# Kernel tuning notes

Hardware: AMD Instinct MI355X
Metric: run time of the kernel (lower is better)

The kernel has to match this reference:

```python
import math
import jax, jax.numpy as jnp
from jax import lax

D_MODEL = 2048
BATCH = 8
SEQ = 2048
DEPTH = 2
DEC_BATCH = 16
DEC_SEQ = 16
PAST_LEN = 2048

CHUNK = 64
QBLOCK = 128
PLE_DIM = 256
MIX_WIDTH = D_MODEL
ATTN_WIDTH = MIX_WIDTH // 2
SSM_WIDTH = MIX_WIDTH - ATTN_WIDTH
HEAD_DIM = 128
N_HEADS = ATTN_WIDTH // HEAD_DIM
SSM_GROUP = 16
N_SSM_GROUPS = SSM_WIDTH // SSM_GROUP
SSM_STATE = 64
D_FF = ((8 * D_MODEL + 3 * 256 - 1) // (3 * 256)) * 256
IN_COLS = 3 * ATTN_WIDTH + N_HEADS + SSM_WIDTH
EPS = 1e-6
NEG_INF = -1e30


def rms_norm(x, g):
    xf = x.astype(jnp.float32)
    y = xf * lax.rsqrt(jnp.mean(xf * xf, axis=-1, keepdims=True) + EPS)
    return (y * g.astype(jnp.float32)).astype(x.dtype)


def fox_attend(q, k, v, cq, ck, pos_q, pos_k):
    s = jnp.einsum('bqhd,bkhd->bhqk', q, k, preferred_element_type=jnp.float32) * (HEAD_DIM ** -0.5)
    bias = cq.astype(jnp.float32).transpose(0, 2, 1)[..., :, None] - ck.astype(jnp.float32).transpose(0, 2, 1)[..., None, :]
    s = jnp.where(pos_k[None, :] <= pos_q[:, None], s + bias, NEG_INF)
    p = jax.nn.softmax(s, axis=-1)
    return jnp.einsum('bhqk,bkhd->bqhd', p.astype(v.dtype), v)


def fox_prompt(q, k, v, c):
    b, t, h, d = q.shape
    nb = t // QBLOCK
    pos = jnp.arange(t)
    qb = q.reshape(b, nb, QBLOCK, h, d).transpose(1, 0, 2, 3, 4)
    cb = c.reshape(b, nb, QBLOCK, h).transpose(1, 0, 2, 3)
    pb = pos.reshape(nb, QBLOCK)

    def one_block(args):
        qi, ci, pi = args
        return fox_attend(qi, k, v, ci, c, pi, pos)

    out = lax.map(one_block, (qb, cb, pb))
    return out.transpose(1, 0, 2, 3, 4).reshape(b, t, h * d)


def s5_mixer(u, x0_re, x0_im, a_re, a_im, log_dt, b_re, b_im, c_re, c_im, d_skip, w_glu, b_glu):
    f32 = jnp.float32
    bsz, t, _ = u.shape
    ug = u.astype(f32).reshape(bsz, t, N_SSM_GROUPS, SSM_GROUP)
    ar, ai = a_re.astype(f32), a_im.astype(f32)
    dt = jnp.exp(log_dt.astype(f32))[:, None]
    mag = jnp.exp(ar * dt)
    ang = ai * dt
    abar_re, abar_im = mag * jnp.cos(ang), mag * jnp.sin(ang)
    den = ar * ar + ai * ai
    nr, ni = abar_re - 1.0, abar_im
    coef_re = (nr * ar + ni * ai) / den
    coef_im = (ni * ar - nr * ai) / den
    br, bi = b_re.astype(f32), b_im.astype(f32)
    bbar_re = coef_re[..., None] * br - coef_im[..., None] * bi
    bbar_im = coef_re[..., None] * bi + coef_im[..., None] * br
    bu_re = jnp.einsum('gpc,btgc->btgp', bbar_re, ug)
    bu_im = jnp.einsum('gpc,btgc->btgp', bbar_im, ug)
    x0r, x0i = x0_re.astype(f32), x0_im.astype(f32)
    bu_re = bu_re.at[:, 0].add(abar_re * x0r - abar_im * x0i)
    bu_im = bu_im.at[:, 0].add(abar_re * x0i + abar_im * x0r)
    a_r = jnp.broadcast_to(abar_re, bu_re.shape)
    a_i = jnp.broadcast_to(abar_im, bu_re.shape)

    def combine(e1, e2):
        a1r, a1i, b1r, b1i = e1
        a2r, a2i, b2r, b2i = e2
        return (a2r * a1r - a2i * a1i,
                a2r * a1i + a2i * a1r,
                a2r * b1r - a2i * b1i + b2r,
                a2r * b1i + a2i * b1r + b2i)

    _, _, xr, xi = lax.associative_scan(combine, (a_r, a_i, bu_re, bu_im), axis=1)
    y = (jnp.einsum('gcp,btgp->btgc', c_re.astype(f32), xr)
         - jnp.einsum('gcp,btgp->btgc', c_im.astype(f32), xi)
         + d_skip.astype(f32).reshape(N_SSM_GROUPS, SSM_GROUP) * ug)
    g = jax.nn.gelu(y.reshape(bsz, t, SSM_WIDTH))
    out = g * jax.nn.sigmoid(g @ w_glu.astype(f32) + b_glu.astype(f32))
    return out.astype(u.dtype), xr[:, -1], xi[:, -1]


def trunk_layer(x, p_i, k_past, v_past, logf_past, s_re, s_im,
                g_mix, w_in, b_f, g_q, g_k, a_re, a_im, log_dt, b_re, b_im, c_re, c_im,
                d_skip, w_glu, b_glu, g_attn_out, g_ssm_out, w_out, g_ffn, w_gate, w_up,
                w_down, g_ple, w_ple_gate, w_ple_proj):
    bsz, t, _ = x.shape
    a = rms_norm(x, g_mix)
    proj = a @ w_in
    q = proj[..., :ATTN_WIDTH].reshape(bsz, t, N_HEADS, HEAD_DIM)
    k = proj[..., ATTN_WIDTH:2 * ATTN_WIDTH].reshape(bsz, t, N_HEADS, HEAD_DIM)
    v = proj[..., 2 * ATTN_WIDTH:3 * ATTN_WIDTH].reshape(bsz, t, N_HEADS, HEAD_DIM)
    f_logit = proj[..., 3 * ATTN_WIDTH:3 * ATTN_WIDTH + N_HEADS]
    u = proj[..., 3 * ATTN_WIDTH + N_HEADS:]
    q = rms_norm(q, g_q)
    k = rms_norm(k, g_k)
    logf = jax.nn.log_sigmoid((f_logit + b_f).astype(jnp.float32))
    if k_past is None:
        c = jnp.cumsum(logf, axis=1)
        attn = fox_prompt(q, k, v, c)
    else:
        past = k_past.shape[1]
        k_all = jnp.concatenate([k_past.astype(k.dtype), k], axis=1)
        v_all = jnp.concatenate([v_past.astype(v.dtype), v], axis=1)
        c_all = jnp.cumsum(jnp.concatenate([logf_past.astype(jnp.float32), logf], axis=1), axis=1)
        pos_k = jnp.arange(past + t)
        pos_q = past + jnp.arange(t)
        attn = fox_attend(q, k_all, v_all, c_all[:, past:], c_all, pos_q, pos_k).reshape(bsz, t, ATTN_WIDTH)
    ssm, s_re_new, s_im_new = s5_mixer(u, s_re, s_im, a_re, a_im, log_dt, b_re, b_im,
                                       c_re, c_im, d_skip, w_glu, b_glu)
    merged = jnp.concatenate([rms_norm(attn, g_attn_out), rms_norm(ssm, g_ssm_out)], axis=-1)
    h = x + merged @ w_out
    f = rms_norm(h, g_ffn)
    h = h + (jax.nn.silu(f @ w_gate) * (f @ w_up)) @ w_down
    gate = jax.nn.sigmoid(rms_norm(h, g_ple) @ w_ple_gate)
    h = h + gate * (p_i @ w_ple_proj)
    return h, k, v, logf, s_re_new, s_im_new


def setup_inputs(seed: int = 0) -> dict:
    key = jax.random.key(seed)
    ks = iter(jax.random.split(key, 48))
    f32 = jnp.float32

    def nrm(shape, scale):
        return scale * jax.random.normal(next(ks), shape, f32)

    def gain(shape):
        return 1.0 + nrm(shape, 0.02)

    L, G, P = DEPTH, N_SSM_GROUPS, SSM_STATE
    return {
        'x_prompt': nrm((BATCH, SEQ, D_MODEL), 1.0),
        'x_sample': nrm((DEC_BATCH, DEC_SEQ, D_MODEL), 1.0),
        'cache_k': nrm((L, DEC_BATCH, PAST_LEN, N_HEADS, HEAD_DIM), 1.0),
        'cache_v': nrm((L, DEC_BATCH, PAST_LEN, N_HEADS, HEAD_DIM), 1.0),
        'cache_logf': jax.nn.log_sigmoid(3.0 + nrm((L, DEC_BATCH, PAST_LEN, N_HEADS), 1.0)),
        'state_ssm_re': nrm((L, DEC_BATCH, G, P), 0.1),
        'state_ssm_im': nrm((L, DEC_BATCH, G, P), 0.1),
        'p_prompt': nrm((L, BATCH, SEQ, PLE_DIM), 1.0),
        'p_sample': nrm((L, DEC_BATCH, DEC_SEQ, PLE_DIM), 1.0),
        'g_mix': gain((L, D_MODEL)),
        'w_in': nrm((L, D_MODEL, IN_COLS), D_MODEL ** -0.5),
        'b_f': 3.0 + nrm((L, N_HEADS), 0.5),
        'g_q': gain((L, HEAD_DIM)),
        'g_k': gain((L, HEAD_DIM)),
        'a_re': -0.5 + nrm((L, G, P), 0.01),
        'a_im': math.pi * jnp.arange(P, dtype=f32)[None, None, :] + nrm((L, G, P), 0.01),
        'log_dt': jax.random.uniform(next(ks), (L, G), f32, math.log(1e-3), math.log(1e-1)),
        'b_re': nrm((L, G, P, SSM_GROUP), (2 * SSM_GROUP) ** -0.5),
        'b_im': nrm((L, G, P, SSM_GROUP), (2 * SSM_GROUP) ** -0.5),
        'c_re': nrm((L, G, SSM_GROUP, P), (2 * P) ** -0.5),
        'c_im': nrm((L, G, SSM_GROUP, P), (2 * P) ** -0.5),
        'd_skip': nrm((L, SSM_WIDTH), 1.0),
        'w_glu': nrm((L, SSM_WIDTH, SSM_WIDTH), SSM_WIDTH ** -0.5),
        'b_glu': nrm((L, SSM_WIDTH), 0.02),
        'g_attn_out': gain((L, ATTN_WIDTH)),
        'g_ssm_out': gain((L, SSM_WIDTH)),
        'w_out': nrm((L, MIX_WIDTH, D_MODEL), MIX_WIDTH ** -0.5),
        'g_ffn': gain((L, D_MODEL)),
        'w_gate': nrm((L, D_MODEL, D_FF), D_MODEL ** -0.5),
        'w_up': nrm((L, D_MODEL, D_FF), D_MODEL ** -0.5),
        'w_down': nrm((L, D_FF, D_MODEL), D_FF ** -0.5),
        'g_ple': gain((L, D_MODEL)),
        'w_ple_gate': nrm((L, D_MODEL, D_MODEL), D_MODEL ** -0.5),
        'w_ple_proj': nrm((L, PLE_DIM, D_MODEL), PLE_DIM ** -0.5),
    }


def reference(x_prompt, x_sample, cache_k, cache_v, cache_logf, state_ssm_re, state_ssm_im,
              p_prompt, p_sample, g_mix, w_in, b_f, g_q, g_k, a_re, a_im, log_dt, b_re, b_im,
              c_re, c_im, d_skip, w_glu, b_glu, g_attn_out, g_ssm_out, w_out, g_ffn, w_gate,
              w_up, w_down, g_ple, w_ple_gate, w_ple_proj):
    assert x_sample.shape[1] <= CHUNK
    zero_state = jnp.zeros((x_prompt.shape[0], N_SSM_GROUPS, SSM_STATE), jnp.float32)
    hp, hs = x_prompt, x_sample
    kp, vp, fp, srp, sip = [], [], [], [], []
    ksm, vsm, fsm, srs, sis = [], [], [], [], []
    for i in range(DEPTH):
        w = (g_mix[i], w_in[i], b_f[i], g_q[i], g_k[i], a_re[i], a_im[i], log_dt[i], b_re[i],
             b_im[i], c_re[i], c_im[i], d_skip[i], w_glu[i], b_glu[i], g_attn_out[i],
             g_ssm_out[i], w_out[i], g_ffn[i], w_gate[i], w_up[i], w_down[i], g_ple[i],
             w_ple_gate[i], w_ple_proj[i])
        hp, k1, v1, f1, r1, m1 = trunk_layer(hp, p_prompt[i], None, None, None,
                                             zero_state, zero_state, *w)
        hs, k2, v2, f2, r2, m2 = trunk_layer(hs, p_sample[i], cache_k[i], cache_v[i], cache_logf[i],
                                             state_ssm_re[i], state_ssm_im[i], *w)
        kp.append(k1); vp.append(v1); fp.append(f1); srp.append(r1); sip.append(m1)
        ksm.append(k2); vsm.append(v2); fsm.append(f2); srs.append(r2); sis.append(m2)
    y_prompt, y_sample = hp, hs
    k_prompt, v_prompt, logf_prompt = jnp.stack(kp), jnp.stack(vp), jnp.stack(fp)
    ssm_re_prompt, ssm_im_prompt = jnp.stack(srp), jnp.stack(sip)
    k_sample, v_sample, logf_sample = jnp.stack(ksm), jnp.stack(vsm), jnp.stack(fsm)
    ssm_re_sample, ssm_im_sample = jnp.stack(srs), jnp.stack(sis)
    return (y_prompt, y_sample, k_prompt, v_prompt, logf_prompt, ssm_re_prompt, ssm_im_prompt,
            k_sample, v_sample, logf_sample, ssm_re_sample, ssm_im_sample)
```

## Files before the change

### kernel.hip

```cpp
#include <hip/hip_runtime.h>
#include <cstdio>
#include <cstdint>

#define LAS __attribute__((address_space(3)))
#define GAS __attribute__((address_space(1)))
typedef unsigned short bf16;
typedef short bf16x8 __attribute__((ext_vector_type(8)));
typedef short s16x4 __attribute__((ext_vector_type(4)));
typedef float f32x4 __attribute__((ext_vector_type(4)));
typedef float f32x2 __attribute__((ext_vector_type(2)));
typedef float f32x16 __attribute__((ext_vector_type(16)));
typedef unsigned u32x4 __attribute__((ext_vector_type(4)));
typedef unsigned u32x2 __attribute__((ext_vector_type(2)));

constexpr int D = 2048, MP = 16384, MS = 256, MT = MP + MS, NH = 8, HD = 128, AW = 1024, SW = 1024, NG = 64, NP = 64, DFF = 5632, PLE = 256, INC = 4104;
constexpr int NL = 2, PAST = 2048, SEQ = 2048, DSEQ = 16, NBAT = 8, DBAT = 16, NGU = 2 * DFF;
constexpr float EPS = 1e-6f;
constexpr float QSCALE = 0.08838834764831845f * 1.4426950408889634f;
constexpr float LOG2E = 1.4426950408889634f;
constexpr int SS = 64;

constexpr size_t O_YP = 0, O_YS = O_YP + (size_t)MP * D, O_KP = O_YS + (size_t)MS * D, O_VP = O_KP + (size_t)NL * MP * AW, O_LFP = O_VP + (size_t)NL * MP * AW,
                 O_SRP = O_LFP + (size_t)NL * MP * NH, O_SIP = O_SRP + (size_t)NL * NBAT * NG * NP, O_KS = O_SIP + (size_t)NL * NBAT * NG * NP, O_VS = O_KS + (size_t)NL * MS * AW,
                 O_LFS = O_VS + (size_t)NL * MS * AW, O_SRS = O_LFS + (size_t)NL * MS * NH, O_SIS = O_SRS + (size_t)NL * DBAT * NG * NP, O_END = O_SIS + (size_t)NL * DBAT * NG * NP;
// ... 490 lines not shown
        __builtin_amdgcn_s_sleep(1);
        if ((++sp & 255u) == 0u) { if (xb_ld(&bar[XB_TMO])) break; if (sp > XB_SPIN_CAP) { atomicAdd(&bar[XB_TMO], 1u); break; } }
    }
    nloc = mine > 0u ? mine : 1u; nx = cnt > 0u ? cnt : 1u;
}

__device__ __forceinline__ void xcd_barrier(const XcdBarrier& b) {
    asm volatile("s_waitcnt vmcnt(0)" ::: "memory");
    __syncthreads();
    if (threadIdx.x == 0) {
        unsigned* bar = b.bar;
        __builtin_amdgcn_s_waitcnt(0);
        unsigned nloc = b.st[0], nx = b.st[1];
        if (nloc == 0u) { xcd_barrier_complete(bar, b.x, nloc, nx); b.st[0] = nloc; b.st[1] = nx; }
        const unsigned old = xb_add(&bar[XB_XSUB(b.x)], 1u);
        const unsigned gen = old / nloc;
        if (old + 1u == (gen + 1u) * nloc) {
            __builtin_amdgcn_fence(__ATOMIC_RELEASE, "agent");
            asm volatile("s_waitcnt vmcnt(0)" ::: "memory");
            const unsigned og = xb_add(&bar[XB_TOP], 1u);
            const unsigned tg = og / nx;
            if (og + 1u == (tg + 1u) * nx) xb_add(&bar[XB_TOPGEN], 1u);
            else XB_SPIN(xb_ld(&bar[XB_TOPGEN]) == tg, bar);
            __builtin_amdgcn_fence(__ATOMIC_ACQUIRE, "agent");
            xb_add(&bar[XB_XGEN(b.x)], 1u);
            asm volatile("s_waitcnt vmcnt(0)" ::: "memory");
        } else {
            XB_SPIN(xb_ld(&bar[XB_XGEN(b.x)]) == gen, bar);
            __builtin_amdgcn_fence(__ATOMIC_ACQUIRE, "agent");
            asm volatile("s_waitcnt vmcnt(0)" ::: "memory");
        }
    }
    __syncthreads();
}


namespace pg8 {
constexpr int BM = 256, BK = 64, HALF = 128, HTB = HALF * BK * 2, STAGE_BYTES = 8 * HTB, NXCD = 8, WGM = 8;
__host__ __device__ __forceinline__ int lds_byte(int r, int c) { const int st = (r >> 4) * 2 + (c >> 5), rr = r & 15, cc = c & 31, ob = rr * 64 + cc * 2; return st * 1024 + (ob ^ (((ob >> 9) & 1) << 5)); }
__host__ __device__ __forceinline__ void stage_rc(int b, int& R, int& C) { const int st = b / 1024, sb = b % 1024, swz = sb ^ (((sb >> 9) & 1) << 5); R = (st >> 1) * 16 + swz / 64; C = (st & 1) * 32 + (swz % 64) / 2; }
struct Unit { int pm, pn; };
struct Gemm { const bf16* A; const bf16* Bt; int M, N, K; };
struct StaticOrder {
    int nM, nN, nwg, G, c;
    __host__ __device__ __forceinline__ void init(int M, int N, int G_, int c_) { nM = M / BM; nN = N / BM; nwg = nM * nN; G = G_; c = c_; }
    __host__ __device__ __forceinline__ bool next(int i, Unit& u) const {
        const long L = (long)i * G + c; if (L >= nwg) return false;
        int wgid = (int)L; { const int q = nwg / NXCD, r = nwg % NXCD, xcd = wgid % NXCD, off = wgid / NXCD; wgid = (xcd < r ? xcd * (q + 1) : r * (q + 1) + (xcd - r) * q) + off; }
        const int nig = WGM * nN, gid = wgid / nig, fm = gid * WGM, gsz = (nM - fm) < WGM ? (nM - fm) : WGM;
        u.pm = fm + ((wgid % nig) % gsz); u.pn = (wgid % nig) / gsz; return true;
    }
};
template <bool PAIR, class F>
__device__ __forceinline__ void epi256(const f32x4 (&acc)[2][2][4][2], const Unit& u, int wr, int wc, int fr, int fq, const F& f, LAS float* red, int tid) {
    LAS float* rtab = red + 1600;
    if (F::HAS_RS) { if (tid < 256) rtab[tid] = f.row_begin(u.pm * BM + tid);
        asm volatile("s_waitcnt lgkmcnt(0)" ::: "memory"); __builtin_amdgcn_s_barrier(); asm volatile("" ::: "memory"); }
    if constexpr (F::QKN) {
        if (u.pn < 8) {
            LAS float* r2 = red - 4096;
#pragma unroll
            for (int ai = 0; ai < 2; ++ai)
#pragma unroll
                for (int m = 0; m < 4; ++m) { const int rl = ai * HALF + wr * 64 + m * 16 + fr; const float rs = rtab[rl];
#pragma unroll
                    for (int bj = 0; bj < 2; ++bj) { const f32x4 a = acc[ai][bj][m][0] * rs, b = acc[ai][bj][m][1] * rs; float ss = sumsq4(a) + sumsq4(b);
                        ss += __shfl_xor(ss, 16); ss += __shfl_xor(ss, 32); if (fq == 0) r2[(rl * 2 + bj) * 4 + wc] = ss; } }
            asm volatile("s_waitcnt lgkmcnt(0)" ::: "memory"); __builtin_amdgcn_s_barrier(); asm volatile("" ::: "memory");
            const bool isq = u.pn < 4; const float* gv = isq ? f.gq : f.gk;
#pragma unroll
            for (int ai = 0; ai < 2; ++ai)
#pragma unroll
                for (int m = 0; m < 4; ++m) { const int rl = ai * HALF + wr * 64 + m * 16 + fr, row = u.pm * BM + rl; const float rs = rtab[rl];
#pragma unroll
                    for (int bj = 0; bj < 2; ++bj) { const f32x4 p4 = *(const LAS f32x4*)(r2 + (rl * 2 + bj) * 4);
                        const float sc = rs * rsqrtf(((p4.x + p4.y) + (p4.z + p4.w)) * (1.0f / HD) + EPS) * (isq ? QSCALE : 1.0f);
#pragma unroll
                        for (int n = 0; n < 2; ++n) { const int d = wc * 32 + n * 16 + 4 * fq, col = (u.pn & 3) * BM + bj * HALF + d; const f32x4 o = acc[ai][bj][m][n] * sc * *(const f32x4*)(gv + d);
                            if (isq) st_bf4(f.qb + (size_t)row * AW + col, o);
                            else { *(f32x4*)(f.kP + (size_t)row * AW + col) = o; st_bf4(f.kb + (size_t)row * AW + col, o); } } }
                    if (m & 1) asm volatile("" ::: "memory"); }
            return;
        }
    }
#pragma unroll
    for (int ai = 0; ai < 2; ++ai)
#pragma unroll
        for (int m = 0; m < 4; ++m) {
            const int rl = ai * HALF + wr * 64 + m * 16 + fr, row = u.pm * BM + rl; const float rs = F::HAS_RS ? rtab[rl] : 1.f; float ss = 0.f;
            if constexpr (PAIR) {
#pragma unroll
                for (int n = 0; n < 2; ++n) ss += f.apply2(rs, row, u.pn * HALF + wc * 32 + n * 16 + 4 * fq, acc[ai][0][m][n], acc[ai][1][m][n]);
            } else {
#pragma unroll
                for (int bj = 0; bj < 2; ++bj)
#pragma unroll
                    for (int n = 0; n < 2; ++n) ss += f.apply(rs, row, u.pn * BM + bj * HALF + wc * 32 + n * 16 + 4 * fq, acc[ai][bj][m][n]);
            }
            if (F::STATS) { ss += __shfl_xor(ss, 16); ss += __shfl_xor(ss, 32); if (fq == 0) red[rl * 4 + wc] = ss; }
            if (m == 3) asm volatile("" ::: "memory");
        }
    if (F::STATS) {
        asm volatile("s_waitcnt lgkmcnt(0)" ::: "memory"); __builtin_amdgcn_s_barrier(); asm volatile("" ::: "memory");
        if (tid < 256) { const f32x4 p = *(const LAS f32x4*)(red + tid * 4); f.st[(size_t)(u.pm * BM + tid) * SS + u.pn] = (p.x + p.y) + (p.z + p.w); }
    }
}
template <bool PAIR, class F>
__device__ __forceinline__ void gemm_phase(LAS unsigned char* lds, LAS float* red, const Gemm g, const StaticOrder& S, const F& E, int tid) {
    asm volatile("" : "+v"(tid));
    const int wid = __builtin_amdgcn_readfirstlane(tid >> 6), lane = tid & 63, wr = wid >> 2, wc = wid & 3, fr = lane & 15, fq = lane >> 4;
    const int K = g.K, nt = K / BK;
    unsigned voffA[2];
#pragma unroll
    for (int i = 0; i < 2; ++i) { int R, C; stage_rc(tid * 16 + i * 8192, R, C); voffA[i] = (unsigned)(R * K + C) * 2u; }
    const size_t kstep = (size_t)(BK * 2), hstep = (size_t)HALF * K * 2, tstep = 2 * hstep;
    const unsigned ldsw = (unsigned)wid * 1024u;
    const int aoff = lds_byte(wr * 64 + fr, fq * 8), boff = lds_byte(wc * 32 + fr, fq * 8);
#define PG8_SA(b, h) (((b) * 2 + (h)) * HTB)
#define PG8_SB(b, h) ((4 + (b) * 2 + (h)) * HTB)
#define PG8_STAGE(bufoff, gbase) do { _Pragma("unroll") for (int _i = 0; _i < 2; ++_i) \
        __builtin_amdgcn_global_load_lds((const unsigned*)((const char*)(gbase) + voffA[_i]), (LAS unsigned*)(lds + (bufoff) + ldsw + _i * 8192), 16, 0, 0); } while (0)
#define PG8_LDA(dst, b, h) do { _Pragma("unroll") for (int m = 0; m < 4; ++m) _Pragma("unroll") for (int k = 0; k < 2; ++k) dst[m][k] = *(const LAS bf16x8*)(lds + PG8_SA(b, h) + aoff + m * 2048 + k * 1024); } while (0)
#define PG8_LDB(dst, b, h) do { _Pragma("unroll") for (int n = 0; n < 2; ++n) _Pragma("unroll") for (int k = 0; k < 2; ++k) dst[n][k] = *(const LAS bf16x8*)(lds + PG8_SB(b, h) + boff + n * 2048 + k * 1024); } while (0)
#define PG8_MMA(ai, bj, At, Bt) do { __builtin_amdgcn_s_setprio(1); _Pragma("unroll") for (int m = 0; m < 4; ++m) _Pragma("unroll") for (int n = 0; n < 2; ++n) _Pragma("unroll") for (int k = 0; k < 2; ++k) \
        acc[ai][bj][m][n] = __builtin_amdgcn_mfma_f32_16x16x32_bf16(Bt[n][k], At[m][k], acc[ai][bj][m][n], 0, 0, 0); __builtin_amdgcn_s_setprio(0); } while (0)
#define PG8_WAIT_V(n) asm volatile("s_waitcnt vmcnt(" #n ")" ::: "memory")
#define PG8_WAIT_L(n) asm volatile("s_waitcnt lgkmcnt(" #n ")" ::: "memory")
#define PG8_BAR __builtin_amdgcn_s_barrier()
#define PG8_SCHED __builtin_amdgcn_sched_barrier(0)
    Unit cur, nxt; int ui = 0;
    if (!S.next(0, cur)) return;
    f32x4 acc[2][2][4][2];
#pragma unroll
    for (int a = 0; a < 2; ++a)
#pragma unroll
        for (int b = 0; b < 2; ++b)
#pragma unroll
            for (int m = 0; m < 4; ++m)
#pragma unroll
                for (int n = 0; n < 2; ++n) acc[a][b][m][n] = (f32x4){0.f, 0.f, 0.f, 0.f};
    bf16x8 At[4][2], B0[2][2], B1[2][2];
    const char* cA = (const char*)g.A + (size_t)cur.pm * tstep; const char* cB = (const char*)g.Bt + (size_t)cur.pn * tstep;
    PG8_STAGE(PG8_SB(0, 0), cB); PG8_STAGE(PG8_SB(0, 1), cB + hstep); PG8_STAGE(PG8_SA(0, 0), cA); PG8_STAGE(PG8_SA(0, 1), cA + hstep);
    if (wr == 1) PG8_BAR;
    PG8_WAIT_V(2); PG8_BAR;
    PG8_STAGE(PG8_SB(1, 0), cB + kstep); PG8_STAGE(PG8_SA(1, 0), cA + kstep); PG8_STAGE(PG8_SB(1, 1), cB + hstep + kstep);
    PG8_WAIT_V(6); PG8_BAR;
    for (;;) {
        const bool has_next = S.next(ui + 1, nxt);
        const char* nA = has_next ? (const char*)g.A + (size_t)nxt.pm * tstep : cA; const char* nB = has_next ? (const char*)g.Bt + (size_t)nxt.pn * tstep : cB;
        for (int t = 0; t < nt; t += 2) {
            const bool last = (t == nt - 2);
            const char* a1 = cA + (size_t)(t + 1) * kstep;
            const char* a2 = last ? nA : cA + (size_t)(t + 2) * kstep; const char* b2 = last ? nB : cB + (size_t)(t + 2) * kstep;
            const char* a3 = a2 + kstep; const char* b3 = b2 + kstep;
            if constexpr (F::MID) { if (t == nt / 2) {
#pragma unroll
                for (int ai = 0; ai < 2; ++ai)
#pragma unroll
                    for (int m = 0; m < 4; ++m) { const float sc = E.mid_tab[ui * BM + ai * HALF + wr * 64 + m * 16 + fr];
#pragma unroll
                        for (int bj = 0; bj < 2; ++bj)
#pragma unroll
                            for (int n = 0; n < 2; ++n) acc[ai][bj][m][n] = acc[ai][bj][m][n] * sc; }
            } }
            PG8_LDB(B0, 0, 0); PG8_LDB(B1, 0, 1); PG8_SCHED; PG8_LDA(At, 0, 0); PG8_STAGE(PG8_SA(1, 1), a1 + hstep);
            PG8_WAIT_V(8); PG8_WAIT_L(0); PG8_BAR; PG8_MMA(0, 0, At, B0); PG8_MMA(0, 1, At, B1); PG8_BAR; PG8_SCHED;
            PG8_LDA(At, 0, 1); PG8_STAGE(PG8_SB(0, 0), b2); PG8_STAGE(PG8_SB(0, 1), b2 + hstep); PG8_STAGE(PG8_SA(0, 0), a2);
            PG8_WAIT_V(8); PG8_WAIT_L(0); PG8_BAR; PG8_MMA(1, 0, At, B0); PG8_MMA(1, 1, At, B1); PG8_BAR; PG8_SCHED;
            PG8_LDB(B0, 1, 0); PG8_LDB(B1, 1, 1); PG8_SCHED; PG8_LDA(At, 1, 0); PG8_STAGE(PG8_SA(0, 1), a2 + hstep);
            PG8_WAIT_V(8); PG8_WAIT_L(0); PG8_BAR; PG8_MMA(0, 0, At, B0); PG8_MMA(0, 1, At, B1); PG8_BAR; PG8_SCHED;
            PG8_LDA(At, 1, 1); PG8_STAGE(PG8_SB(1, 0), b3); PG8_STAGE(PG8_SB(1, 1), b3 + hstep); PG8_STAGE(PG8_SA(1, 0), a3);
            PG8_WAIT_V(8); PG8_WAIT_L(0); PG8_BAR; PG8_MMA(1, 0, At, B0); PG8_MMA(1, 1, At, B1); PG8_BAR; PG8_SCHED;
        }
        if (wr == 0) PG8_BAR;
        epi256<PAIR>(acc, cur, wr, wc, fr, fq, E, red, tid);
        if (!has_next) break;
#pragma unroll
        for (int a = 0; a < 2; ++a)
#pragma unroll
            for (int b = 0; b < 2; ++b)
#pragma unroll
                for (int m = 0; m < 4; ++m)
#pragma unroll
                    for (int n = 0; n < 2; ++n) acc[a][b][m][n] = (f32x4){0.f, 0.f, 0.f, 0.f};
        cur = nxt; cA = nA; cB = nB; ++ui;
        if (wr == 1) PG8_BAR;
    }
    PG8_WAIT_V(0);
    PG8_BAR;
#undef PG8_SA
#undef PG8_SB
#undef PG8_STAGE
#undef PG8_LDA
#undef PG8_LDB
#undef PG8_MMA
#undef PG8_WAIT_V
#undef PG8_WAIT_L
#undef PG8_BAR
#undef PG8_SCHED
}
}

namespace att {
typedef short v4i16_t __attribute__((ext_vector_type(4)));
__device__ __forceinline__ int kswz(int row, int colB) { return row * 256 + (colB ^ ((row & 7) << 4)); }
__device__ __forceinline__ s16x4 vtr(const LAS unsigned char* p) { return __builtin_bit_cast(s16x4, __builtin_amdgcn_ds_read_tr16_b64_v4i16((LAS v4i16_t*)p)); }
__device__ __forceinline__ bf16x8 pack8(const f32x16& p, int b) {
    u32x4 w; w.x = cvtpk(p[b + 0], p[b + 1]); w.y = cvtpk(p[b + 2], p[b + 3]); w.z = cvtpk(p[b + 4], p[b + 5]); w.w = cvtpk(p[b + 6], p[b + 7]); return __builtin_bit_cast(bf16x8, w);
}
struct State { f32x16 o[4]; float m, l; };
template <int NBK, int VBS, bool MASK>
__device__ __forceinline__ void tile(State& S, const bf16x8 (&qr)[8], const LAS unsigned char* Kb, const LAS unsigned char* Vb, const LAS float* ckp, float cq, int dq, int lane) {
    const int r32 = lane & 31, h2 = lane >> 5;
    f32x16 p[NBK];
#pragma unroll
    for (int nb = 0; nb < NBK; ++nb) p[nb] = (f32x16){0.f, 0.f, 0.f, 0.f, 0.f, 0.f, 0.f, 0.f, 0.f, 0.f, 0.f, 0.f, 0.f, 0.f, 0.f, 0.f};
    const int kx = (r32 & 7) << 4;
    const LAS unsigned char* kp4[4];
#pragma unroll
    for (int j = 0; j < 4; ++j) kp4[j] = Kb + r32 * 256 + ((32 * j + 16 * h2) ^ kx);
#pragma unroll
    for (int kq = 0; kq < 4; ++kq) {
        bf16x8 kf[2][NBK];
#pragma unroll
        for (int j = 0; j < 2; ++j)
#pragma unroll
            for (int nb = 0; nb < NBK; ++nb) kf[j][nb] = *(const LAS bf16x8*)(kp4[(2 * kq + j) & 3] + ((2 * kq + j) >> 2) * 128 + nb * 8192);
#pragma unroll
// ... 195 lines not shown
                else w_ = __builtin_bit_cast(u32x4, R[2 * ps]); \
                if (isv) *(LAS u32x4*)(lds + P_V + (buf) * P_VSZ + (ch >> 2) * P_VBS + row * 64 + (ch & 3) * 16) = w_; else *(LAS u32x4*)(lds + P_K + (buf) * 16384 + kswz(row, ch * 16)) = w_; } } } while (0)
#define SMP_BAR() do { asm volatile("s_waitcnt lgkmcnt(0)" ::: "memory"); __builtin_amdgcn_s_barrier(); asm volatile("" ::: "memory"); } while (0)
        if (wave < 2) {
            SMP_BAR();
            for (int t = 0; t < 33; ++t) { const int cur = t & 1;
                const LAS unsigned char* Kb = lds + P_K + cur * 16384 + wave * 8192; const LAS unsigned char* Vb = lds + P_V + cur * P_VSZ + wave * 2048;
                if (t < 32) tile<1, P_VBS, false>(S, qr, Kb, Vb, cl + 64 * t + 32 * wave, cq, 0, lane);
                else if (wave == 0) tile<1, P_VBS, true>(S, qr, Kb, Vb, cl + PAST, cq, qi, lane);
                SMP_BAR(); }
        } else {
            f32x4 RA[12], RB[12];
            SMP_LOAD(RA, 0); SMP_WRITE(RA, 0, 0); SMP_LOAD(RA, 1); SMP_LOAD(RB, 2);
            SMP_BAR();
#define SMP_STEP(R, t) do { if ((t) + 1 < 33) SMP_WRITE(R, (t) + 1, ((t) & 1) ^ 1); if ((t) + 3 < 33) SMP_LOAD(R, (t) + 3); SMP_BAR(); } while (0)
            for (int t = 0; t < 32; t += 2) { SMP_STEP(RA, t); SMP_STEP(RB, t + 1); }
            SMP_STEP(RA, 32);
        }
        asm volatile("s_waitcnt vmcnt(0)" ::: "memory");
#undef SMP_BAR
#undef SMP_STEP
#undef SMP_LOAD
#undef SMP_WRITE
        const float lt = S.l + __shfl_xor(S.l, 32);
        LAS float* cmb = (LAS float*)lds; LAS float* ml = (LAS float*)(lds + 32768);
        int u_ = tid; asm volatile("" : "+v"(u_));
        { const int r32 = u_ & 31, h2 = (u_ >> 5) & 1;
        if (wave < 2 && r32 < 16) {
#pragma unroll
            for (int d = 0; d < 4; ++d)
#pragma unroll
                for (int g = 0; g < 4; ++g) *(LAS f32x4*)(cmb + (wave * 16 + r32) * 128 + 32 * d + 8 * g + 4 * h2) = (f32x4){S.o[d][4 * g], S.o[d][4 * g + 1], S.o[d][4 * g + 2], S.o[d][4 * g + 3]};
            if (h2 == 0) { ml[(wave * 16 + r32) * 2] = S.m; ml[(wave * 16 + r32) * 2 + 1] = lt; }
        } }
        __syncthreads();
        { const int q = u_ >> 5, d4 = (u_ & 31) * 4;
          const float m0 = ml[q * 2], m1 = ml[(16 + q) * 2], M = fmaxf(m0, m1), f0 = __builtin_amdgcn_exp2f(m0 - M), f1 = __builtin_amdgcn_exp2f(m1 - M);
          const float L = ml[q * 2 + 1] * f0 + ml[(16 + q) * 2 + 1] * f1;
          f32x4 acc = *(const LAS f32x4*)(cmb + q * 128 + d4) * f0 + *(const LAS f32x4*)(cmb + (16 + q) * 128 + d4) * f1;
          const float inv = 1.0f / L; acc = acc * inv;
          const size_t orow = (size_t)MP + b * DSEQ + q; st_bf4(mg + orow * D + h * HD + d4, acc);
          float ss = sumsq4(acc);
#pragma unroll
          for (int k = 1; k < 32; k <<= 1) ss += __builtin_bit_cast(float, __builtin_amdgcn_ds_bpermute(((u_ & 63) ^ k) << 2, __builtin_bit_cast(int, ss)));
          if ((u_ & 31) == 0) sta[orow * SS + h] = ss; }
        __syncthreads();
    }
#endif
}
}

namespace ssm {
constexpr int IMB = 6144, IMW = 2 * IMB, E_OFF = 8 * IMW;
struct Cx { float r0, i0, r1, i1; };
template <bool OUT>
__device__ __forceinline__ void chunk(const bf16* ub, bf16* gs, size_t ubase0, size_t ubase1, size_t grow0, size_t grow1, int t0, int nsteps, const bf16x8 (&bfr)[4], const bf16x8 (&cfr)[4],
                                      float ar0, float ai0, float ar1, float ai1, f32x4 dsk, Cx& x, LAS unsigned char* img, int lane) {
    asm volatile("" : "+v"(lane));
    const int r32 = lane & 31, h2 = lane >> 5, quad = lane >> 4, c16 = lane & 15;
    const int bsel = (r32 >> 2) & 1, ti = (r32 & 3) + 4 * (r32 >> 3);
    const bf16* up = ub + (bsel ? ubase1 : ubase0) + (size_t)(t0 + ti) * 16 + 8 * h2;
    LAS unsigned char* wp = img + (r32 >> 3) * 384 + (r32 & 7) * 32 + 8 * h2;
    const LAS unsigned char* rp = img + quad * 384 + ((lane >> 2) & 3) * 32 + (lane & 3) * 8;
    const f32x16 z16 = (f32x16){0.f, 0.f, 0.f, 0.f, 0.f, 0.f, 0.f, 0.f, 0.f, 0.f, 0.f, 0.f, 0.f, 0.f, 0.f, 0.f};
    bf16x8 ufn = *(const bf16x8*)up;
    for (int s = 0; s < nsteps; ++s) {
        const bf16x8 uf = ufn;
        if (s + 1 < nsteps) ufn = *(const bf16x8*)(up + (size_t)(s + 1) * 256);
        u32x2 uw[2];
        if (OUT) {
#pragma unroll
            for (int mb = 0; mb < 2; ++mb) { const int tok = t0 + 16 * s + 4 * (2 * mb + (c16 >> 3)) + (c16 & 3); const size_t ubq = ((c16 >> 2) & 1) ? ubase1 : ubase0;
                uw[mb] = *(const u32x2*)(ub + ubq + (size_t)tok * 16 + 4 * quad); }
        }
        f32x16 a0 = __builtin_amdgcn_mfma_f32_32x32x16_bf16(uf, bfr[0], z16, 0, 0, 0), a1 = __builtin_amdgcn_mfma_f32_32x32x16_bf16(uf, bfr[1], z16, 0, 0, 0);
        f32x16 a2 = __builtin_amdgcn_mfma_f32_32x32x16_bf16(uf, bfr[2], z16, 0, 0, 0), a3 = __builtin_amdgcn_mfma_f32_32x32x16_bf16(uf, bfr[3], z16, 0, 0, 0);
#pragma unroll
        for (int i = 0; i < 16; ++i) {
            const float n0r = ar0 * x.r0 - ai0 * x.i0 + a0[i], n0i = ar0 * x.i0 + ai0 * x.r0 + a2[i]; x.r0 = n0r; x.i0 = n0i;
            const float n1r = ar1 * x.r1 - ai1 * x.i1 + a1[i], n1i = ar1 * x.i1 + ai1 * x.r1 + a3[i]; x.r1 = n1r; x.i1 = n1i;
            if (OUT) { a0[i] = n0r; a2[i] = n0i; a1[i] = n1r; a3[i] = n1i; }
        }
        if (OUT) {
#pragma unroll
            for (int gq = 0; gq < 4; ++gq) { const int o = (gq >> 1) * IMB + (gq & 1) * 16;
                u32x2 w; w.x = cvtpk(a0[4 * gq], a0[4 * gq + 1]); w.y = cvtpk(a0[4 * gq + 2], a0[4 * gq + 3]); *(LAS u32x2*)(wp + o) = w;
                w.x = cvtpk(a1[4 * gq], a1[4 * gq + 1]); w.y = cvtpk(a1[4 * gq + 2], a1[4 * gq + 3]); *(LAS u32x2*)(wp + o + 1536) = w;
                w.x = cvtpk(a2[4 * gq], a2[4 * gq + 1]); w.y = cvtpk(a2[4 * gq + 2], a2[4 * gq + 3]); *(LAS u32x2*)(wp + o + 3072) = w;
                w.x = cvtpk(a3[4 * gq], a3[4 * gq + 1]); w.y = cvtpk(a3[4 * gq + 2], a3[4 * gq + 3]); *(LAS u32x2*)(wp + o + 4608) = w; }
            asm volatile("s_waitcnt lgkmcnt(0)" ::: "memory");
#pragma unroll
            for (int mb = 0; mb < 2; ++mb) {
                f32x4 y = (f32x4){0.f, 0.f, 0.f, 0.f};
#pragma unroll
                for (int ks = 0; ks < 4; ++ks) { const s16x4 lo = att::vtr(rp + mb * IMB + ks * 1536), hi = att::vtr(rp + mb * IMB + ks * 1536 + 128);
                    const bf16x8 xf = (bf16x8){lo[0], lo[1], lo[2], lo[3], hi[0], hi[1], hi[2], hi[3]};
                    y = __builtin_amdgcn_mfma_f32_16x16x32_bf16(cfr[ks], xf, y, 0, 0, 0); }
                const int tok = t0 + 16 * s + 4 * (2 * mb + (c16 >> 3)) + (c16 & 3); const size_t grq = ((c16 >> 2) & 1) ? grow1 : grow0;
                const float v0 = gelu_tanh_(y[0] + dsk.x * bflo(uw[mb].x)), v1 = gelu_tanh_(y[1] + dsk.y * bfhi(uw[mb].x)), v2 = gelu_tanh_(y[2] + dsk.z * bflo(uw[mb].y)), v3 = gelu_tanh_(y[3] + dsk.w * bfhi(uw[mb].y));
                u32x2 o; o.x = cvtpk(v0, v1); o.y = cvtpk(v2, v3); *(u32x2*)(gs + (grq + tok) * SW + 4 * quad) = o;
            }
            asm volatile("s_waitcnt lgkmcnt(0)" ::: "memory");
        }
    }
}
__device__ __forceinline__ void ssm_phase(const Ctx& c, int l, LAS unsigned char* lds, int G, int bx, int tid) {
    asm volatile("" : "+v"(tid));
    const int lane = tid & 63, wave = __builtin_amdgcn_readfirstlane(tid >> 6), r32 = lane & 31, h2 = lane >> 5, quad = lane >> 4, c16 = lane & 15;
    const Lw w = layer_w(c, l); const bf16* ub = (const bf16*)(c.ws + WS_UB); bf16* gs = (bf16*)(c.ws + WS_GS);
    LAS unsigned char* img = lds + wave * IMW; LAS float* E = (LAS float*)(lds + E_OFF);
    for (int item = bx; item < NG * 4 + NG; item += G) {
        const bool smp = item >= NG * 4; const int g = smp ? item - NG * 4 : item >> 2, bp = smp ? wave : item & 3, b0 = 2 * bp, T = smp ? DSEQ : SEQ;
        bf16x8 bfr[4], cfr[4];
#pragma unroll
        for (int nb = 0; nb < 4; ++nb) bfr[nb] = *(const bf16x8*)(w.bcat + ((size_t)g * 128 + 32 * nb + r32) * 16 + 8 * h2);
#pragma unroll
        for (int ks = 0; ks < 4; ++ks) cfr[ks] = *(const bf16x8*)(w.ccat + ((size_t)g * 16 + c16) * 128 + 32 * ks + 8 * quad);
        const float ar0 = w.abr[g * NP + r32], ai0 = w.abi[g * NP + r32], ar1 = w.abr[g * NP + 32 + r32], ai1 = w.abi[g * NP + 32 + r32];
        const f32x4 dsk = *(const f32x4*)(c.in[21] + l * SW + g * 16 + 4 * quad);
        const size_t ub0 = (smp ? UB_S_OFF : 0) + ((size_t)b0 * NG + g) * T * 16, ub1 = ub0 + (size_t)NG * T * 16;
        const size_t gr0 = smp ? (size_t)MP + b0 * DSEQ : (size_t)b0 * SEQ, gr1 = gr0 + T;
        bf16* gsg = gs + g * 16;
        Cx x; x.r0 = 0.f; x.i0 = 0.f; x.r1 = 0.f; x.i1 = 0.f;
        if (!smp) {
            chunk<false>(ub, gsg, ub0, ub1, gr0, gr1, wave * 256, 16, bfr, cfr, ar0, ai0, ar1, ai1, dsk, x, img, lane);
            E[(wave * 4 + 0) * 64 + lane] = x.r0; E[(wave * 4 + 1) * 64 + lane] = x.i0; E[(wave * 4 + 2) * 64 + lane] = x.r1; E[(wave * 4 + 3) * 64 + lane] = x.i1;
            __syncthreads();
            float p0r = ar0, p0i = ai0, p1r = ar1, p1i = ai1;
#pragma unroll
            for (int k = 0; k < 8; ++k) { const float t0r = p0r * p0r - p0i * p0i, t0i = (p0r + p0r) * p0i, t1r = p1r * p1r - p1i * p1i, t1i = (p1r + p1r) * p1i; p0r = t0r; p0i = t0i; p1r = t1r; p1i = t1i; }
            x.r0 = 0.f; x.i0 = 0.f; x.r1 = 0.f; x.i1 = 0.f;
            for (int ww = 0; ww < wave; ++ww) {
                const float e0r = E[(ww * 4 + 0) * 64 + lane], e0i = E[(ww * 4 + 1) * 64 + lane], e1r = E[(ww * 4 + 2) * 64 + lane], e1i = E[(ww * 4 + 3) * 64 + lane];
                const float n0r = p0r * x.r0 - p0i * x.i0 + e0r, n0i = p0r * x.i0 + p0i * x.r0 + e0i, n1r = p1r * x.r1 - p1i * x.i1 + e1r, n1i = p1r * x.i1 + p1i * x.r1 + e1i;
                x.r0 = n0r; x.i0 = n0i; x.r1 = n1r; x.i1 = n1i; }
            chunk<true>(ub, gsg, ub0, ub1, gr0, gr1, wave * 256, 16, bfr, cfr, ar0, ai0, ar1, ai1, dsk, x, img, lane);
            __syncthreads();
        } else {
            const size_t so = (((size_t)l * DBAT + b0 + h2) * NG + g) * NP + r32;
            x.r0 = c.in[5][so]; x.i0 = c.in[6][so]; x.r1 = c.in[5][so + 32]; x.i1 = c.in[6][so + 32];
            chunk<true>(ub, gsg, ub0, ub1, gr0, gr1, 0, 1, bfr, cfr, ar0, ai0, ar1, ai1, dsk, x, img, lane);
        }
        if (smp || wave == 7) {
            float* sre = c.out + (smp ? O_SRS + (((size_t)l * DBAT + b0 + h2) * NG + g) * NP : O_SRP + (((size_t)l * NBAT + b0 + h2) * NG + g) * NP);
            float* sim = c.out + (smp ? O_SIS + (((size_t)l * DBAT + b0 + h2) * NG + g) * NP : O_SIP + (((size_t)l * NBAT + b0 + h2) * NG + g) * NP);
            sre[r32] = x.r0; sre[r32 + 32] = x.r1; sim[r32] = x.i0; sim[r32 + 32] = x.i1;
        }
    }
// ... 134 lines not shown


__device__ __forceinline__ Ctx ctx_from_kernarg() {
    Ctx c{};
#if defined(__HIP_DEVICE_COMPILE__)
    typedef const __attribute__((address_space(4))) unsigned long long* kptr_t;
    kptr_t kp = (kptr_t)__builtin_amdgcn_kernarg_segment_ptr(); asm volatile("" : "+s"(kp));
#pragma unroll
    for (int i = 0; i < 34; ++i) c.in[i] = (const float*)(GAS const float*)kp[i];
    c.out = (float*)(GAS float*)kp[34]; c.ws = (unsigned char*)(GAS unsigned char*)kp[35];
#endif
    return c;
}

constexpr int CW_BAR = 4096;
constexpr int LDS_BYTES = 155648;
constexpr int RED_OFF = 147456;
constexpr int MISC_OFF = 153600;
constexpr int MTAB_OFF = 151552;
__global__ __launch_bounds__(512, 2) void mega(Ctx c0) {
    extern __shared__ __attribute__((aligned(16))) unsigned char lds_raw[];
    LAS unsigned char* lds = (LAS unsigned char*)lds_raw; LAS float* red = (LAS float*)(lds + RED_OFF);
    const int G0 = gridDim.x, bx0 = blockIdx.x, wave0 = __builtin_amdgcn_readfirstlane(threadIdx.x >> 6);
#define LANE_ID() ({ int _l; asm volatile("v_mbcnt_lo_u32_b32 %0, -1, 0\n\tv_mbcnt_hi_u32_b32 %0, -1, %0" : "=v"(_l)); _l; })
    volatile LAS unsigned* misc = (volatile LAS unsigned*)(lds + MISC_OFF);
    if (threadIdx.x < 64) misc[threadIdx.x] = 0u;
    __syncthreads();
    (void)xcd_barrier_post((unsigned*)(c0.ws + WS_CTL) + CW_BAR, misc + 8);
#define GRID_SYNC() do { GAS unsigned char* _w = (GAS unsigned char*)ctx_from_kernarg().ws; XcdBarrier _b; _b.bar = (unsigned*)((unsigned char*)_w + WS_CTL) + CW_BAR; _b.x = xb_xcc_id(); _b.st = misc + 8; xcd_barrier(_b); } while (0)
#define PHASE_CTX int bx = bx0, G = G0; asm volatile("" : "+s"(bx), "+s"(G)); const int lane = LANE_ID(), wave = wave0, tid = wave * 64 + lane, gw = bx * 8 + wave, ngw = G * 8; (void)tid; (void)gw; (void)ngw; \
    Ctx c = ctx_from_kernarg();     \
    const Lw w = layer_w(c, l); (void)w; \
    bf16* xb = (bf16*)(c.ws + WS_XB); float* hf = (float*)(c.ws + WS_HF); bf16* hb = (bf16*)(c.ws + WS_HB); bf16* pp = (bf16*)(c.ws + WS_PP); bf16* pb = (bf16*)(c.ws + WS_PB) + (size_t)l * MT * PLE; \
    bf16* qb = (bf16*)(c.ws + WS_QB); bf16* vb = (bf16*)(c.ws + WS_VB); bf16* ub = (bf16*)(c.ws + WS_UB); bf16* gs = (bf16*)(c.ws + WS_GS); bf16* mg = (bf16*)(c.ws + WS_MG); bf16* act = (bf16*)(c.ws + WS_ACT); \
    (void)xb; (void)hf; (void)hb; (void)pp; (void)pb; (void)qb; (void)vb; (void)ub; (void)gs; (void)mg; (void)act;
    { const int lane = LANE_ID(), wave = wave0; p0_prologue(c0, lds, bx0 * 8 + wave, G0 * 8, wave, lane); }
    GRID_SYNC();
#define STAG(it) (((it) == 0) == ((bx0 & 1) == 0))
    for (int l = 0; l < NL; ++l) {
        const int nsxP = l == 0 ? 1 : D / 256, nsxS = l == 0 ? 1 : D / 32;
        { PHASE_CTX EpiIn e{stat_ptr(c, ST_X), nsxP, nsxS, nullptr, qb, vb, ub, c.out + O_KP + (size_t)l * MP * AW, c.out + O_KS + (size_t)l * MS * AW, c.out + O_VP + (size_t)l * MP * AW, c.out + O_VS + (size_t)l * MS * AW, (bf16*)(c.ws + WS_KB), c.in[12] + l * HD, c.in[13] + l * HD};
          EpiF ef{stat_ptr(c, ST_X), nsxP, nsxS, nullptr, c.in[11] + l * NH, c.out + O_LFP + (size_t)l * MP * NH, c.out + O_LFS + (size_t)l * MS * NH};
          const int ord = (bx0 & 3) == 0 ? 0x24 : (bx0 & 3) == 1 ? 0x12 : (bx0 & 3) == 2 ? 0x18 : 0x09;
          for (int it = 0; it < 3; ++it) {
              const int part = (ord >> (2 * it)) & 3;
              if (part == 0) { GArgs g{xb, D, w.win, D, D, MP, 4, 4096 / 32, 0}; sq2_gemm(lds, g, e, G, bx, tid); }
              else if (part == 1) { GArgs gf{xb, D, w.wf, D, D, 0, MP / 64, 1, 0}; sq2_gemm(lds, gf, ef, G, G - 1 - bx, tid); }
              else { pg8::Gemm gg{xb, w.win, MP, 4096, D}; pg8::StaticOrder S; S.init(MP, 4096, G, bx); pg8::gemm_phase<false>(lds, red, gg, S, e, tid); }
          } }
        GRID_SYNC();
        { PHASE_CTX ssm::ssm_phase(c, l, lds, G, bx, tid); }
        { PHASE_CTX qknorm_rows(c, l, gw, ngw, lane); flogit_rows(c, l, ngw - 1 - gw, ngw, lane, nsxS); }
        GRID_SYNC();
        { PHASE_CTX att::attn_phase(c, l, lds, G, bx, tid); }
        { PHASE_CTX EpiGlu e{stat_ptr(c, ST_S), c.in[23] + l * SW, gs, mg};
          GArgs g{gs, SW, w.wglu, SW, SW, MP, 4, SW / 32, 0}; sq2_gemm(lds, g, e, G, bx, tid);
          pg8::Gemm gg{gs, w.wglu, MP, SW, SW}; pg8::StaticOrder S; S.init(MP, SW, G, bx); pg8::gemm_phase<false>(lds, red, gg, S, e, tid); }
        GRID_SYNC();
        { PHASE_CTX LAS float* mtab = (LAS float*)(lds + MTAB_OFF);
          EpiOut e{stat_ptr(c, ST_H), stat_ptr(c, ST_A), stat_ptr(c, ST_S), SW / 256, SW / 32, c.in[0], c.in[1], (const bf16*)xb, hb, mtab};
          for (int it = 0; it < 2; ++it) {
          if (STAG(it)) { GArgs g{mg, D, w.wout, D, D, MP, 4, D / 32, AW}; sq2_gemm(lds, g, e, G, bx, tid); continue; }
          pg8::Gemm gg{mg, w.wout, MP, D, D}; pg8::StaticOrder S; S.init(MP, D, G, bx);
          { int t2 = tid; asm volatile("" : "+v"(t2)); for (int i = 0; i < 2; ++i) { pg8::Unit u; if (S.next(i, u) && (t2 >> 8) == i) mtab[t2] = e.mid_scale(u.pm * 256 + (t2 & 255)); } }
          __syncthreads();
          pg8::gemm_phase<false>(lds, red, gg, S, e, tid); } }
        GRID_SYNC();
        for (int it = 0; it < 2; ++it) {
        if (STAG(it)) { PHASE_CTX EpiGU e{nullptr, stat_ptr(c, ST_H), D / 256, D / 32, act};
          GArgs g{hb, D, w.wgu, D, D, MP, 1, DFF / 32, 0}; sk_gemm<2, true>(lds, g, e, G, bx, tid);
          pg8::Gemm gg{hb, w.wgu, MP, NGU, D}; pg8::StaticOrder S; S.init(MP, NGU, G, bx); pg8::gemm_phase<true>(lds, red, gg, S, e, tid); }
        else { PHASE_CTX
          EpiPP e{nullptr, pp};
          GArgs g{pb, PLE, w.wpp, PLE, PLE, MP, 1, D / 32, 0}; sk_gemm<1, false>(lds, g, e, G, (bx + G - 176) % G, tid);
          pg8::Gemm gg{pb, w.wpp, MP, D, PLE}; pg8::StaticOrder S; S.init(MP, D, G, bx); pg8::gemm_phase<false>(lds, red, gg, S, e, tid); } }
        GRID_SYNC();
        { PHASE_CTX EpiDown e{stat_ptr(c, ST_H2), hb};
          for (int it = 0; it < 2; ++it) {
              if (STAG(it)) { GArgs g{act, DFF, w.wdown, DFF, DFF, MP, 4, D / 32, 0}; sq2_gemm(lds, g, e, G, bx, tid); }
              else { pg8::Gemm gg{act, w.wdown, MP, D, DFF}; pg8::StaticOrder S; S.init(MP, D, G, bx); pg8::gemm_phase<false>(lds, red, gg, S, e, tid); } } }
        GRID_SYNC();
        { PHASE_CTX EpiPle e{stat_ptr(c, ST_X), stat_ptr(c, ST_H2), D / 256, D / 32, pp, hb, xb, c.out + O_YP, c.out + O_YS, l == NL - 1 ? 1 : 0};
          for (int it = 0; it < 2; ++it) {
              if (STAG(it)) { GArgs g{hb, D, w.wple, D, D, MP, 4, D / 32, 0}; sq2_gemm(lds, g, e, G, bx, tid); }
              else { pg8::Gemm gg{hb, w.wple, MP, D, D}; pg8::StaticOrder S; S.init(MP, D, G, bx); pg8::gemm_phase<false>(lds, red, gg, S, e, tid); } } }
        if (l + 1 < NL) GRID_SYNC();
    }
}

extern "C" void kernel_launch(void* const* d_in, const int* in_sizes, int n_in, void* d_out, int out_size, void* d_ws, size_t ws_size, hipStream_t stream) {
    if (n_in != 34 || (size_t)out_size != O_END || ws_size < WS_END) { fprintf(stderr, "kernel_launch: unexpected sizes n_in %d out %d (want %zu) ws %zu (want %zu)\n", n_in, out_size, (size_t)O_END, ws_size, (size_t)WS_END); return; }
    static int grid = 0;
    if (grid == 0) {
        int dev = 0, cus = 0, per_cu = 0;
        if (hipGetDevice(&dev) != hipSuccess || hipDeviceGetAttribute(&cus, hipDeviceAttributeMultiprocessorCount, dev) != hipSuccess) { fprintf(stderr, "kernel_launch: device query failed\n"); grid = -1; return; }
        if (hipFuncSetAttribute((const void*)mega, hipFuncAttributeMaxDynamicSharedMemorySize, LDS_BYTES) != hipSuccess) { fprintf(stderr, "kernel_launch: hipFuncSetAttribute failed\n"); grid = -1; return; }
        if (hipOccupancyMaxActiveBlocksPerMultiprocessor(&per_cu, (const void*)mega, 512, LDS_BYTES) != hipSuccess || per_cu < 1) { fprintf(stderr, "kernel_launch: occupancy query says %d blocks per CU\n", per_cu); (void)hipGetLastError(); per_cu = 1; }
        grid = cus;
    }
    if (grid < 0) return;
    (void)hipMemsetAsync((char*)d_ws + WS_CTL, 0, CTL_BYTES, stream);
    Ctx c{}; for (int i = 0; i < 34; ++i) c.in[i] = (const float*)d_in[i]; c.out = (float*)d_out; c.ws = (unsigned char*)d_ws;
    hipLaunchKernelGGL(mega, dim3(grid), dim3(512), LDS_BYTES, stream, c);
}
```

Measured before the change: 4.043 ms.

## Stagger attention and GLU phases, pad SSM LDS image, reuse row-scale table

Three unrelated changes. First, the pg8 epilogue skips refilling the per-row scale table and its barrier when consecutive tiles share the same M block. Second, the SSM chunk routine pads its LDS staging image (40-byte column stride) to cut bank conflicts, and writes the complex recurrence as explicit FMAs with fmed3 to pin the operation order. Third, the attention phase and the GLU GEMM now run in alternating order across blocks (STAG), so blocks lean on different resources at the same time, with extra __syncthreads between the two halves.

New measurement: 3.975 ms, median of 3. About the same (-1.7%).

```diff
diff --git a/kernel.hip b/kernel.hip
--- a/kernel.hip
+++ b/kernel.hip
@@ -566,9 +566,9 @@
     }
 };
 template <bool PAIR, class F>
-__device__ __forceinline__ void epi256(const f32x4 (&acc)[2][2][4][2], const Unit& u, int wr, int wc, int fr, int fq, const F& f, LAS float* red, int tid) {
+__device__ __forceinline__ void epi256(const f32x4 (&acc)[2][2][4][2], const Unit& u, int wr, int wc, int fr, int fq, const F& f, LAS float* red, int tid, bool fill) {
     LAS float* rtab = red + 1600;
-    if (F::HAS_RS) { if (tid < 256) rtab[tid] = f.row_begin(u.pm * BM + tid);
+    if (F::HAS_RS && fill) { if (tid < 256) rtab[tid] = f.row_begin(u.pm * BM + tid);
         asm volatile("s_waitcnt lgkmcnt(0)" ::: "memory"); __builtin_amdgcn_s_barrier(); asm volatile("" ::: "memory"); }
     if constexpr (F::QKN) {
         if (u.pn < 8) {
@@ -642,7 +642,7 @@
 #define PG8_WAIT_L(n) asm volatile("s_waitcnt lgkmcnt(" #n ")" ::: "memory")
 #define PG8_BAR __builtin_amdgcn_s_barrier()
 #define PG8_SCHED __builtin_amdgcn_sched_barrier(0)
-    Unit cur, nxt; int ui = 0;
+    Unit cur, nxt; int ui = 0, rt_pm = -1;
     if (!S.next(0, cur)) return;
     f32x4 acc[2][2][4][2];
 #pragma unroll
@@ -688,7 +688,7 @@
             PG8_WAIT_V(8); PG8_WAIT_L(0); PG8_BAR; PG8_MMA(1, 0, At, B0); PG8_MMA(1, 1, At, B1); PG8_BAR; PG8_SCHED;
         }
         if (wr == 0) PG8_BAR;
-        epi256<PAIR>(acc, cur, wr, wc, fr, fq, E, red, tid);
+        epi256<PAIR>(acc, cur, wr, wc, fr, fq, E, red, tid, cur.pm != rt_pm); rt_pm = cur.pm;
         if (!has_next) break;
 #pragma unroll
         for (int a = 0; a < 2; ++a)
@@ -990,7 +990,10 @@
 
 namespace ssm {
 constexpr int IMB = 6144, IMW = 2 * IMB, E_OFF = 8 * IMW;
+constexpr int IM_C = 40, IM_G = 8 * IM_C, IM_P = 4 * IM_G;
 struct Cx { float r0, i0, r1, i1; };
+__device__ __forceinline__ float afma(float a, float b, float c) { float d; asm("v_fma_f32 %0, %1, %2, %3" : "=v"(d) : "v"(a), "v"(b), "v"(c)); return d; }
+__device__ __forceinline__ float idv(float a) { return __builtin_amdgcn_fmed3f(a, a, a); }
 template <bool OUT>
 __device__ __forceinline__ void chunk(const bf16* ub, bf16* gs, size_t ubase0, size_t ubase1, size_t grow0, size_t grow1, int t0, int nsteps, const bf16x8 (&bfr)[4], const bf16x8 (&cfr)[4],
                                       float ar0, float ai0, float ar1, float ai1, f32x4 dsk, Cx& x, LAS unsigned char* img, int lane) {
@@ -998,9 +1001,10 @@
     const int r32 = lane & 31, h2 = lane >> 5, quad = lane >> 4, c16 = lane & 15;
     const int bsel = (r32 >> 2) & 1, ti = (r32 & 3) + 4 * (r32 >> 3);
     const bf16* up = ub + (bsel ? ubase1 : ubase0) + (size_t)(t0 + ti) * 16 + 8 * h2;
-    LAS unsigned char* wp = img + (r32 >> 3) * 384 + (r32 & 7) * 32 + 8 * h2;
-    const LAS unsigned char* rp = img + quad * 384 + ((lane >> 2) & 3) * 32 + (lane & 3) * 8;
+    LAS unsigned char* wp = img + (r32 >> 3) * IM_G + (r32 & 7) * IM_C + 8 * h2;
+    const LAS unsigned char* rp = img + quad * IM_G + ((lane >> 2) & 3) * IM_C + (lane & 3) * 8;
     const f32x16 z16 = (f32x16){0.f, 0.f, 0.f, 0.f, 0.f, 0.f, 0.f, 0.f, 0.f, 0.f, 0.f, 0.f, 0.f, 0.f, 0.f, 0.f};
+    const float nai0 = -ai0, nai1 = -ai1;
     bf16x8 ufn = *(const bf16x8*)up;
     for (int s = 0; s < nsteps; ++s) {
         const bf16x8 uf = ufn;
@@ -1015,23 +1019,23 @@
         f32x16 a2 = __builtin_amdgcn_mfma_f32_32x32x16_bf16(uf, bfr[2], z16, 0, 0, 0), a3 = __builtin_amdgcn_mfma_f32_32x32x16_bf16(uf, bfr[3], z16, 0, 0, 0);
 #pragma unroll
         for (int i = 0; i < 16; ++i) {
-            const float n0r = ar0 * x.r0 - ai0 * x.i0 + a0[i], n0i = ar0 * x.i0 + ai0 * x.r0 + a2[i]; x.r0 = n0r; x.i0 = n0i;
-            const float n1r = ar1 * x.r1 - ai1 * x.i1 + a1[i], n1i = ar1 * x.i1 + ai1 * x.r1 + a3[i]; x.r1 = n1r; x.i1 = n1i;
+            const float n0r = afma(ar0, x.r0, afma(nai0, x.i0, idv(a0[i]))), n0i = afma(ar0, x.i0, afma(ai0, x.r0, idv(a2[i]))); x.r0 = n0r; x.i0 = n0i;
+            const float n1r = afma(ar1, x.r1, afma(nai1, x.i1, idv(a1[i]))), n1i = afma(ar1, x.i1, afma(ai1, x.r1, idv(a3[i]))); x.r1 = n1r; x.i1 = n1i;
             if (OUT) { a0[i] = n0r; a2[i] = n0i; a1[i] = n1r; a3[i] = n1i; }
         }
         if (OUT) {
 #pragma unroll
             for (int gq = 0; gq < 4; ++gq) { const int o = (gq >> 1) * IMB + (gq & 1) * 16;
                 u32x2 w; w.x = cvtpk(a0[4 * gq], a0[4 * gq + 1]); w.y = cvtpk(a0[4 * gq + 2], a0[4 * gq + 3]); *(LAS u32x2*)(wp + o) = w;
-                w.x = cvtpk(a1[4 * gq], a1[4 * gq + 1]); w.y = cvtpk(a1[4 * gq + 2], a1[4 * gq + 3]); *(LAS u32x2*)(wp + o + 1536) = w;
-                w.x = cvtpk(a2[4 * gq], a2[4 * gq + 1]); w.y = cvtpk(a2[4 * gq + 2], a2[4 * gq + 3]); *(LAS u32x2*)(wp + o + 3072) = w;
-                w.x = cvtpk(a3[4 * gq], a3[4 * gq + 1]); w.y = cvtpk(a3[4 * gq + 2], a3[4 * gq + 3]); *(LAS u32x2*)(wp + o + 4608) = w; }
+                w.x = cvtpk(a1[4 * gq], a1[4 * gq + 1]); w.y = cvtpk(a1[4 * gq + 2], a1[4 * gq + 3]); *(LAS u32x2*)(wp + o + IM_P) = w;
+                w.x = cvtpk(a2[4 * gq], a2[4 * gq + 1]); w.y = cvtpk(a2[4 * gq + 2], a2[4 * gq + 3]); *(LAS u32x2*)(wp + o + 2 * IM_P) = w;
+                w.x = cvtpk(a3[4 * gq], a3[4 * gq + 1]); w.y = cvtpk(a3[4 * gq + 2], a3[4 * gq + 3]); *(LAS u32x2*)(wp + o + 3 * IM_P) = w; }
             asm volatile("s_waitcnt lgkmcnt(0)" ::: "memory");
 #pragma unroll
             for (int mb = 0; mb < 2; ++mb) {
                 f32x4 y = (f32x4){0.f, 0.f, 0.f, 0.f};
 #pragma unroll
-                for (int ks = 0; ks < 4; ++ks) { const s16x4 lo = att::vtr(rp + mb * IMB + ks * 1536), hi = att::vtr(rp + mb * IMB + ks * 1536 + 128);
+                for (int ks = 0; ks < 4; ++ks) { const s16x4 lo = att::vtr(rp + mb * IMB + ks * IM_P), hi = att::vtr(rp + mb * IMB + ks * IM_P + 4 * IM_C);
                     const bf16x8 xf = (bf16x8){lo[0], lo[1], lo[2], lo[3], hi[0], hi[1], hi[2], hi[3]};
                     y = __builtin_amdgcn_mfma_f32_16x16x32_bf16(cfr[ks], xf, y, 0, 0, 0); }
                 const int tok = t0 + 16 * s + 4 * (2 * mb + (c16 >> 3)) + (c16 & 3); const size_t grq = ((c16 >> 2) & 1) ? grow1 : grow0;
@@ -1272,10 +1276,11 @@
         { PHASE_CTX ssm::ssm_phase(c, l, lds, G, bx, tid); }
         { PHASE_CTX qknorm_rows(c, l, gw, ngw, lane); flogit_rows(c, l, ngw - 1 - gw, ngw, lane, nsxS); }
         GRID_SYNC();
-        { PHASE_CTX att::attn_phase(c, l, lds, G, bx, tid); }
-        { PHASE_CTX EpiGlu e{stat_ptr(c, ST_S), c.in[23] + l * SW, gs, mg};
+        for (int it = 0; it < 2; ++it) {
+        if (STAG(it)) { PHASE_CTX att::attn_phase(c, l, lds, G, bx, tid); __syncthreads(); }
+        else { PHASE_CTX EpiGlu e{stat_ptr(c, ST_S), c.in[23] + l * SW, gs, mg};
           GArgs g{gs, SW, w.wglu, SW, SW, MP, 4, SW / 32, 0}; sq2_gemm(lds, g, e, G, bx, tid);
-          pg8::Gemm gg{gs, w.wglu, MP, SW, SW}; pg8::StaticOrder S; S.init(MP, SW, G, bx); pg8::gemm_phase<false>(lds, red, gg, S, e, tid); }
+          pg8::Gemm gg{gs, w.wglu, MP, SW, SW}; pg8::StaticOrder S; S.init(MP, SW, G, bx); pg8::gemm_phase<false>(lds, red, gg, S, e, tid); __syncthreads(); } }
         GRID_SYNC();
         { PHASE_CTX LAS float* mtab = (LAS float*)(lds + MTAB_OFF);
           EpiOut e{stat_ptr(c, ST_H), stat_ptr(c, ST_A), stat_ptr(c, ST_S), SW / 256, SW / 32, c.in[0], c.in[1], (const bf16*)xb, hb, mtab};
```
